# Optimization experiments

Hardware: AMD Instinct MI355X
Metric: run time of the kernel (lower is better)

The kernel has to match this reference:

```python
import jax
import jax.numpy as jnp
from jax import lax

D_MODEL = 1024
BATCH = 8
SEQ = 2048
DEPTH = 2

N_MEM = 256
EXPAND = 2
D_INNER = EXPAND * D_MODEL
D_XATTN = D_INNER // 4
XATTN_HEADS = 4
XATTN_HEAD_DIM = D_XATTN // XATTN_HEADS
D_MIX = D_INNER - D_XATTN

MLSTM_HEADS = 4
MLSTM_HEAD_DIM = D_MIX // MLSTM_HEADS
MLSTM_CONV = 4
QKV_BLOCK = 4
N_QKV_BLOCKS = D_MIX // QKV_BLOCK
MLSTM_CHUNK = 64
ML_IN_W = D_MIX + D_XATTN + D_INNER

RWKV_HEAD_DIM = 64
RWKV_HEADS = D_MIX // RWKV_HEAD_DIM
DECAY_RANK = 64
ICLR_RANK = 64
VRES_RANK = 32
GATE_RANK = 128
RW_SHIFT_W = 3 * D_MIX + DECAY_RANK + ICLR_RANK + VRES_RANK + GATE_RANK
RW_IN_W = RW_SHIFT_W + D_XATTN + D_INNER

N_MLSTM = (DEPTH + 1) // 2
N_RWKV = DEPTH // 2

RMS_EPS = 1e-6
MHLN_EPS = 1e-5
RWKV_GN_EPS = 64e-5
L2_EPS = 1e-12


def rms_norm(x, g):
    xf = x.astype(jnp.float32)
    y = xf * lax.rsqrt(jnp.mean(xf * xf, axis=-1, keepdims=True) + RMS_EPS)
    return (y * g.astype(jnp.float32)).astype(x.dtype)


def head_norm(x, n_heads, eps):
    xf = x.astype(jnp.float32).reshape(x.shape[:-1] + (n_heads, -1))
    mu = jnp.mean(xf, axis=-1, keepdims=True)
    var = jnp.mean(jnp.square(xf - mu), axis=-1, keepdims=True)
    return ((xf - mu) * lax.rsqrt(var + eps)).reshape(x.shape)


def causal_dwconv(x, w, b):
    k_w, c = w.shape
    y = lax.conv_general_dilated(x, w[:, None, :].astype(x.dtype), window_strides=(1,),
                                 padding=[(k_w - 1, 0)], dimension_numbers=('NWC', 'WIO', 'NWC'),
                                 feature_group_count=c)
    return y + b.astype(x.dtype)


def blockdiag_linear(x, w):
    xb = x.reshape(x.shape[:-1] + w.shape[:2])
    return jnp.einsum('bsni,nio->bsno', xb, w.astype(x.dtype)).reshape(x.shape)


def token_shift_mix(p, mu):
    prev = jnp.pad(p, ((0, 0), (1, 0), (0, 0)))[:, :-1]
    return p + (prev - p) * mu.astype(p.dtype)


def mlstm_chunkwise(q, k, v, i_pre, logf):
    bsz, nh, seq, dh = q.shape
    n_chunks = seq // MLSTM_CHUNK

    def chunks(t):
        t = t.reshape(t.shape[:2] + (n_chunks, MLSTM_CHUNK) + t.shape[3:])
        return jnp.moveaxis(t, 2, 0)

    causal = jnp.tril(jnp.ones((MLSTM_CHUNK, MLSTM_CHUNK), dtype=bool))

    def step(carry, inp):
        c_st, n_st, m_st = carry
        qb, kb, vb, ib, fb = inp
        b = jnp.cumsum(fb, axis=-1)
        d_mat = jnp.where(causal, b[..., :, None] - b[..., None, :] + ib[..., None, :], -jnp.inf)
        inter = b + m_st[..., None]
        m_t = jnp.maximum(jnp.max(d_mat, axis=-1), inter)
        s = jnp.einsum('bhtd,bhsd->bhts', qb, kb) * jnp.exp(d_mat - m_t[..., None])
        g_in = jnp.exp(inter - m_t)
        num = jnp.einsum('bhts,bhse->bhte', s, vb) + g_in[..., None] * jnp.einsum('bhtd,bhde->bhte', qb, c_st)
        den = jnp.sum(s, axis=-1) + g_in * jnp.einsum('bhtd,bhd->bht', qb, n_st)
        h = num / jnp.maximum(jnp.abs(den), jnp.exp(-m_t))[..., None]
        b_last = b[..., -1]
        w_s = b_last[..., None] - b + ib
        m_new = jnp.maximum(b_last + m_st, jnp.max(w_s, axis=-1))
        kw = kb * jnp.exp(w_s - m_new[..., None])[..., None]
        g_old = jnp.exp(b_last + m_st - m_new)
        c_new = g_old[..., None, None] * c_st + jnp.einsum('bhsd,bhse->bhde', kw, vb)
        n_new = g_old[..., None] * n_st + jnp.sum(kw, axis=2)
        return (c_new, n_new, m_new), h

    init = (jnp.zeros((bsz, nh, dh, dh), jnp.float32), jnp.zeros((bsz, nh, dh), jnp.float32),
            jnp.zeros((bsz, nh), jnp.float32))
    _, hs = lax.scan(step, init, (chunks(q), chunks(k), chunks(v), chunks(i_pre), chunks(logf)))
    return jnp.moveaxis(hs, 0, 2).reshape(bsz, nh, seq, dh)


def mlstm_mixer(u, conv_w, conv_b, wq, wk, wv, w_gate, b_gate, mhn_g, skip):
    bsz, seq, _ = u.shape
    xc = jax.nn.silu(causal_dwconv(u, conv_w, conv_b))
    q = blockdiag_linear(xc, wq)
    k = blockdiag_linear(xc, wk)
    v = blockdiag_linear(u, wv)
    gates = (jnp.concatenate([q, k, v], axis=-1) @ w_gate.astype(u.dtype)).astype(jnp.float32) + b_gate
    i_pre = jnp.moveaxis(gates[..., :MLSTM_HEADS], -1, 1)
    logf = jax.nn.log_sigmoid(jnp.moveaxis(gates[..., MLSTM_HEADS:], -1, 1))

    def heads(t):
        return t.astype(jnp.float32).reshape(bsz, seq, MLSTM_HEADS, MLSTM_HEAD_DIM).transpose(0, 2, 1, 3)

    h = mlstm_chunkwise(heads(q), heads(k) * (MLSTM_HEAD_DIM ** -0.5), heads(v), i_pre, logf)
    h = h.transpose(0, 2, 1, 3).reshape(bsz, seq, D_MIX)
    h = head_norm(h, MLSTM_HEADS, MHLN_EPS) * mhn_g + skip * xc.astype(jnp.float32)
    return h, v


def wkv7_scan(r, w, k, v, a, b):
    bsz, _, nh, n = r.shape

    def step(state, inp):
        r_t, w_t, k_t, v_t, a_t, b_t = inp
        sa = jnp.einsum('bhij,bhj->bhi', state, a_t)
        state = (state * w_t[..., None, :] + sa[..., :, None] * b_t[..., None, :]
                 + v_t[..., :, None] * k_t[..., None, :])
        return state, jnp.einsum('bhij,bhj->bhi', state, r_t)

    s0 = jnp.zeros((bsz, nh, n, n), jnp.float32)
    xs = tuple(jnp.moveaxis(t, 1, 0) for t in (r, w, k, v, a, b))
    _, out = lax.scan(step, s0, xs)
    return jnp.moveaxis(out, 0, 1)


def rwkv7_mixer(p, v_first, w_lora2, w0, a_lora2, a0, v_lora2, v0, g_lora2, k_k, k_a, r_k, lnx_g, lnx_b):
    p = p.astype(jnp.float32)
    bsz, seq, _ = p.shape
    cuts = [D_MIX, 2 * D_MIX, 3 * D_MIX, 3 * D_MIX + DECAY_RANK, 3 * D_MIX + DECAY_RANK + ICLR_RANK,
            3 * D_MIX + DECAY_RANK + ICLR_RANK + VRES_RANK]
    r, k, v, wl, al, vl, gl = jnp.split(p, cuts, axis=-1)
    logw = -jax.nn.softplus(-(w0 + jnp.tanh(wl) @ w_lora2)) - 0.5
    decay = jnp.exp(-jnp.exp(logw))
    a = jax.nn.sigmoid(a0 + al @ a_lora2)
    v = v + (v_first.astype(jnp.float32) - v) * jax.nn.sigmoid(v0 + vl @ v_lora2)
    g = jax.nn.sigmoid(gl) @ g_lora2

    def heads(t):
        return t.reshape(bsz, seq, RWKV_HEADS, RWKV_HEAD_DIM)

    kk = heads(k * k_k)
    kk = kk / jnp.maximum(jnp.sqrt(jnp.sum(kk * kk, axis=-1, keepdims=True)), L2_EPS)
    k = k * (1.0 + (a - 1.0) * k_a)
    rh, kh, vh, ah = heads(r), heads(k), heads(v), heads(a)
    out = wkv7_scan(rh, heads(decay), kh, vh, -kk, kk * ah)
    out = head_norm(out.reshape(bsz, seq, D_MIX), RWKV_HEADS, RWKV_GN_EPS) * lnx_g + lnx_b
    bonus = jnp.sum(rh * kh * r_k, axis=-1, keepdims=True) * vh
    return (out + bonus.reshape(bsz, seq, D_MIX)) * g


def memory_attention(qm, mem_n, w_kv):
    bsz, seq, _ = qm.shape
    km, vm = jnp.split(mem_n @ w_kv.astype(mem_n.dtype), 2, axis=-1)
    q = qm.reshape(bsz, seq, XATTN_HEADS, XATTN_HEAD_DIM)
    km = km.reshape(bsz, -1, XATTN_HEADS, XATTN_HEAD_DIM)
    vm = vm.reshape(bsz, -1, XATTN_HEADS, XATTN_HEAD_DIM)
    s = jnp.einsum('bshd,bmhd->bhsm', q, km).astype(jnp.float32) * (XATTN_HEAD_DIM ** -0.5)
    pr = jax.nn.softmax(s, axis=-1)
    o = jnp.einsum('bhsm,bmhd->bshd', pr, vm.astype(jnp.float32))
    return o.reshape(bsz, seq, D_XATTN)


def setup_inputs(seed: int = 0) -> dict:
    key = jax.random.key(seed)
    ks = iter(jax.random.split(key, 48))
    f32 = jnp.float32

    def nrm(shape, scale):
        return jax.random.normal(next(ks), shape, f32) * scale

    def gain(shape):
        return 1.0 + nrm(shape, 0.02)

    x = nrm((BATCH, SEQ, D_MODEL), 1.0)
    mem = nrm((BATCH, N_MEM, D_MODEL), 1.0)
    norm_g = gain((DEPTH, D_MODEL))
    mem_norm_g = gain((DEPTH, D_MODEL))
    mem_kv_w = nrm((DEPTH, D_MODEL, 2 * D_XATTN), D_MODEL ** -0.5)
    w_out = nrm((DEPTH, D_INNER, D_MODEL), D_INNER ** -0.5)
    ml_w_in = nrm((N_MLSTM, D_MODEL, ML_IN_W), D_MODEL ** -0.5)
    ml_conv_w = nrm((N_MLSTM, MLSTM_CONV, D_MIX), MLSTM_CONV ** -0.5)
    ml_conv_b = nrm((N_MLSTM, D_MIX), 0.01)
    ml_wq = nrm((N_MLSTM, N_QKV_BLOCKS, QKV_BLOCK, QKV_BLOCK), QKV_BLOCK ** -0.5)
    ml_wk = nrm((N_MLSTM, N_QKV_BLOCKS, QKV_BLOCK, QKV_BLOCK), QKV_BLOCK ** -0.5)
    ml_wv = nrm((N_MLSTM, N_QKV_BLOCKS, QKV_BLOCK, QKV_BLOCK), QKV_BLOCK ** -0.5)
    ml_w_gate = nrm((N_MLSTM, 3 * D_MIX, 2 * MLSTM_HEADS), (3 * D_MIX) ** -0.5)
    fgate_bias = jnp.linspace(3.0, 6.0, MLSTM_HEADS, dtype=f32)
    ml_b_gate = jnp.concatenate([nrm((N_MLSTM, MLSTM_HEADS), 0.1),
                                 fgate_bias[None] + nrm((N_MLSTM, MLSTM_HEADS), 0.1)], axis=-1)
    ml_mhn_g = gain((N_MLSTM, D_MIX))
    ml_skip = gain((N_MLSTM, D_MIX))
    rw_w_in = nrm((N_RWKV, D_MODEL, RW_IN_W), D_MODEL ** -0.5)
    rw_mu = jax.random.uniform(next(ks), (N_RWKV, RW_SHIFT_W), f32, 0.0, 1.0)
    rw_w_lora2 = nrm((N_RWKV, DECAY_RANK, D_MIX), 0.5 * DECAY_RANK ** -0.5)
    chan = jnp.linspace(0.0, 1.0, D_MIX, dtype=f32)
    rw_w0 = (-6.5 + 5.0 * chan ** 0.85)[None] + nrm((N_RWKV, D_MIX), 0.1)
    rw_a_lora2 = nrm((N_RWKV, ICLR_RANK, D_MIX), 0.5 * ICLR_RANK ** -0.5)
    rw_a0 = nrm((N_RWKV, D_MIX), 0.1)
    rw_v_lora2 = nrm((N_RWKV, VRES_RANK, D_MIX), 0.5 * VRES_RANK ** -0.5)
    rw_v0 = 1.0 + nrm((N_RWKV, D_MIX), 0.1)
    rw_g_lora2 = nrm((N_RWKV, GATE_RANK, D_MIX), GATE_RANK ** -0.5)
    rw_k_k = 0.85 + nrm((N_RWKV, D_MIX), 0.02)
    rw_k_a = 1.0 + nrm((N_RWKV, D_MIX), 0.02)
    rw_r_k = -0.04 + nrm((N_RWKV, RWKV_HEADS, RWKV_HEAD_DIM), 0.02)
    rw_lnx_g = gain((N_RWKV, D_MIX))
    rw_lnx_b = nrm((N_RWKV, D_MIX), 0.01)
    final_g = gain((D_MODEL,))
    return {'x': x, 'mem': mem, 'norm_g': norm_g, 'mem_norm_g': mem_norm_g, 'mem_kv_w': mem_kv_w,
            'w_out': w_out, 'ml_w_in': ml_w_in, 'ml_conv_w': ml_conv_w, 'ml_conv_b': ml_conv_b,
            'ml_wq': ml_wq, 'ml_wk': ml_wk, 'ml_wv': ml_wv, 'ml_w_gate': ml_w_gate, 'ml_b_gate': ml_b_gate,
            'ml_mhn_g': ml_mhn_g, 'ml_skip': ml_skip, 'rw_w_in': rw_w_in, 'rw_mu': rw_mu,
            'rw_w_lora2': rw_w_lora2, 'rw_w0': rw_w0, 'rw_a_lora2': rw_a_lora2, 'rw_a0': rw_a0,
            'rw_v_lora2': rw_v_lora2, 'rw_v0': rw_v0, 'rw_g_lora2': rw_g_lora2, 'rw_k_k': rw_k_k,
            'rw_k_a': rw_k_a, 'rw_r_k': rw_r_k, 'rw_lnx_g': rw_lnx_g, 'rw_lnx_b': rw_lnx_b,
            'final_g': final_g}


# ... rest of the reference not shown
```

## Files before the change

kernel.hip:

```cpp
#include <hip/hip_runtime.h>
#include <cstdio>
#include <cstdint>

#define LAS __attribute__((address_space(3)))
typedef unsigned short bf16_t;
typedef short bf16x8 __attribute__((ext_vector_type(8)));
typedef short bf16x4 __attribute__((ext_vector_type(4)));
typedef float f32x4 __attribute__((ext_vector_type(4)));
typedef float f32x2 __attribute__((ext_vector_type(2)));
typedef unsigned u32x4 __attribute__((ext_vector_type(4)));
typedef unsigned u32x2 __attribute__((ext_vector_type(2)));

constexpr int NB = 8, SEQ = 2048, DM = 1024, NSEG = 4, SEGT = 512, MS = NB * SEGT;
constexpr int DMIX = 1536, DX = 512, DIN = 2048;
constexpr int ML_W = 4096, RW_SHIFT = 4896, RW_W = 7456;
constexpr int P1W = 5120, P2W = 2560;
constexpr size_t MiB = 1u << 20;
constexpr size_t OFF_WT0 = 0, OFF_WT1 = 8 * MiB, OFF_WO0T = 23 * MiB, OFF_WO1T = 27 * MiB, OFF_WKVT = 31 * MiB  ,
                 OFF_KMEM = 35 * MiB  , OFF_LORAT = 43 * MiB, OFF_MISC = 45 * MiB,
                 OFF_CST = 46 * MiB, OFF_NST = 65 * MiB, OFF_RST = 65 * MiB + 512 * 1024, OFF_H = 69 * MiB, OFF_VF = 77 * MiB,
                 OFF_SEG = 89 * MiB, OFF_MEMN = 248 * MiB;
constexpr size_t OFF_BAR = OFF_MISC, OFF_UTAIL = OFF_MISC + 64 * 1024, OFF_PTAIL = OFF_MISC + 256 * 1024;
constexpr size_t S0_P0 = 0, S0_Q = 32 * MiB, S0_K = 44 * MiB, S0_KT = 56 * MiB, S0_VT = 68 * MiB, S0_XC = 80 * MiB, S0_HRAW = 92 * MiB,
                 S0_YMEM = 116 * MiB, S0_Y = 120 * MiB, S0_GATE = 136 * MiB;
constexpr size_t S1_P1 = 0, S1_O = 0, S1_Y = 24 * MiB, S1_P2 = 40 * MiB, S1_W = 60 * MiB, S1_A = 84 * MiB, S1_B = 96 * MiB, S1_K = 108 * MiB,
                 S1_Q = 120 * MiB, S1_V = 132 * MiB, S1_G = 144 * MiB, S1_YMEM = 156 * MiB, S1_BRKR = 160 * MiB;
constexpr size_t S0_SLAB = 0  , S1_SLAB = 84 * MiB  ;
constexpr int LDS_BYTES = 150 * 1024;

struct P {
    const float *x, *mem, *norm_g, *mem_norm_g, *mem_kv_w, *w_out, *ml_w_in, *ml_conv_w, *ml_conv_b, *ml_wq, *ml_wk, *ml_wv, *ml_w_gate, *ml_b_gate,
        *ml_mhn_g, *ml_skip, *rw_w_in, *rw_mu, *rw_w_lora2, *rw_w0, *rw_a_lora2, *rw_a0, *rw_v_lora2, *rw_v0, *rw_g_lora2, *rw_k_k, *rw_k_a, *rw_r_k,
        *rw_lnx_g, *rw_lnx_b, *final_g;
    float* out; unsigned char* ws;
};

__device__ __forceinline__ bf16_t f2bf(float f) { unsigned u = __float_as_uint(f); u += 0x7FFFu + ((u >> 16) & 1u); return (bf16_t)(u >> 16); }
__device__ __forceinline__ float bf2f(bf16_t b) { return __uint_as_float(((unsigned)b) << 16); }
__device__ __forceinline__ unsigned pk2(float lo, float hi) { return (unsigned)f2bf(lo) | ((unsigned)f2bf(hi) << 16); }
__device__ __forceinline__ float bflo(unsigned u) { return __uint_as_float(u << 16); }
__device__ __forceinline__ float bfhi(unsigned u) { return __uint_as_float(u & 0xFFFF0000u); }
__device__ __forceinline__ float wsum(float v) {
#pragma unroll
    for (int o = 32; o >= 1; o >>= 1) v += __shfl_xor(v, o);
    return v;
}
__device__ __forceinline__ float sigmoidf_(float x) { return 1.0f / (1.0f + __expf(-x)); }
__device__ __forceinline__ float siluf_(float x) { return x / (1.0f + __expf(-x)); }
__device__ __forceinline__ float softplusf_(float z) { return fmaxf(z, 0.f) + log1pf(__expf(-fabsf(z))); }
template <int CTRL> __device__ __forceinline__ float dpp_add(float v) {
    return v + __int_as_float(__builtin_amdgcn_update_dpp(0, __float_as_int(v), CTRL, 0xF, 0xF, true));
}
__device__ __forceinline__ float row16_allsum(float v) {
    v = dpp_add<0xB1>(v);
    v = dpp_add<0x4E>(v);
    v = dpp_add<0x141>(v);
    v = dpp_add<0x140>(v);
    return v;
}
__device__ __forceinline__ void row16_allsum4(float& a, float& b, float& c, float& d) {
    asm volatile("s_nop 1\n\t"
        "v_add_f32_dpp %0, %0, %0 quad_perm:[1,0,3,2] row_mask:0xf bank_mask:0xf\n\t" "v_add_f32_dpp %1, %1, %1 quad_perm:[1,0,3,2] row_mask:0xf bank_mask:0xf\n\t"
        "v_add_f32_dpp %2, %2, %2 quad_perm:[1,0,3,2] row_mask:0xf bank_mask:0xf\n\t" "v_add_f32_dpp %3, %3, %3 quad_perm:[1,0,3,2] row_mask:0xf bank_mask:0xf\n\t"
        "v_add_f32_dpp %0, %0, %0 quad_perm:[2,3,0,1] row_mask:0xf bank_mask:0xf\n\t" "v_add_f32_dpp %1, %1, %1 quad_perm:[2,3,0,1] row_mask:0xf bank_mask:0xf\n\t"
        "v_add_f32_dpp %2, %2, %2 quad_perm:[2,3,0,1] row_mask:0xf bank_mask:0xf\n\t" "v_add_f32_dpp %3, %3, %3 quad_perm:[2,3,0,1] row_mask:0xf bank_mask:0xf\n\t"
        "v_add_f32_dpp %0, %0, %0 row_half_mirror row_mask:0xf bank_mask:0xf\n\t" "v_add_f32_dpp %1, %1, %1 row_half_mirror row_mask:0xf bank_mask:0xf\n\t"
        "v_add_f32_dpp %2, %2, %2 row_half_mirror row_mask:0xf bank_mask:0xf\n\t" "v_add_f32_dpp %3, %3, %3 row_half_mirror row_mask:0xf bank_mask:0xf\n\t"
        "v_add_f32_dpp %0, %0, %0 row_mirror row_mask:0xf bank_mask:0xf\n\t" "v_add_f32_dpp %1, %1, %1 row_mirror row_mask:0xf bank_mask:0xf\n\t"
        "v_add_f32_dpp %2, %2, %2 row_mirror row_mask:0xf bank_mask:0xf\n\t" "v_add_f32_dpp %3, %3, %3 row_mirror row_mask:0xf bank_mask:0xf\n\t"
        "s_nop 1"
        : "+v"(a), "+v"(b), "+v"(c), "+v"(d));
}
template <int N> __device__ __forceinline__ float dpp_shr_or1(float v) {
    return __int_as_float(__builtin_amdgcn_update_dpp(0x3f800000, __float_as_int(v), 0x110 + N, 0xF, 0xF, false));
}
__device__ __forceinline__ f32x4 mfma16(bf16x8 a, bf16x8 b, f32x4 c) { return __builtin_amdgcn_mfma_f32_16x16x32_bf16(a, b, c, 0, 0, 0); }

namespace pg8 {
constexpr int BM = 256, BK = 64, HALF = 128, HTB = HALF * BK * 2, STAGE_BYTES = 8 * HTB, NXCD = 8, WGM = 8;
__host__ __device__ __forceinline__ int lds_byte(int r, int c) { const int st = (r >> 4) * 2 + (c >> 5), rr = r & 15, cc = c & 31, ob = rr * 64 + cc * 2; return st * 1024 + (ob ^ (((ob >> 9) & 1) << 5)); }
__host__ __device__ __forceinline__ void stage_rc(int b, int& R, int& C) { const int st = b / 1024, sb = b % 1024, swz = sb ^ (((sb >> 9) & 1) << 5); R = (st >> 1) * 16 + swz / 64; C = (st & 1) * 32 + (swz % 64) / 2; }
__host__ __device__ __forceinline__ int perm32(int rho) { const int n = rho >> 4, i = rho & 15; return 8 * (i >> 2) + 4 * n + (i & 3); }

struct Unit { const char* A; const char* B; char* O; int ldc; int pad; };

__device__ __forceinline__ void remap(int wgid, int nM, int nN, int& pm, int& pn) {
    const int nwg = nM * nN;
    { const int q = nwg / NXCD, r = nwg % NXCD, xcd = wgid % NXCD, off = wgid / NXCD; wgid = (xcd < r ? xcd * (q + 1) : r * (q + 1) + (xcd - r) * q) + off; }
    const int nig = WGM * nN, gid = wgid / nig, fm = gid * WGM, gsz = (nM - fm) < WGM ? (nM - fm) : WGM;
    pm = fm + ((wgid % nig) % gsz); pn = (wgid % nig) / gsz;
}

struct EpiBf {
    static constexpr bool PERM = true;
    __device__ __forceinline__ void operator()(const f32x4 (&acc)[2][2][4][2], const Unit& u, int wr, int wc, int fr, int fq) const {
        asm volatile("" : "+v"(fr), "+v"(fq));
        bf16_t* base = (bf16_t*)u.O;
#pragma unroll
        for (int ai = 0; ai < 2; ++ai)
#pragma unroll
            for (int m = 0; m < 4; ++m) { bf16_t* rowp = base + (size_t)(ai * HALF + wr * 64 + m * 16 + fr) * u.ldc + wc * 32 + 8 * fq;
#pragma unroll
                for (int bj = 0; bj < 2; ++bj) { const f32x4 v0 = acc[ai][bj][m][0], v1 = acc[ai][bj][m][1];
                    u32x4 w; w.x = pk2(v0[0], v0[1]); w.y = pk2(v0[2], v0[3]); w.z = pk2(v1[0], v1[1]); w.w = pk2(v1[2], v1[3]);
                    *(u32x4*)(rowp + bj * HALF) = w; } }
    }
};
struct EpiAtomic {
    static constexpr bool PERM = false;
    __device__ __forceinline__ void operator()(const f32x4 (&acc)[2][2][4][2], const Unit& u, int wr, int wc, int fr, int fq) const {
        asm volatile("" : "+v"(fr), "+v"(fq));
        float* base = (float*)u.O;
#pragma unroll
        for (int ai = 0; ai < 2; ++ai)
#pragma unroll
            for (int m = 0; m < 4; ++m) { float* rowp = base + (size_t)(ai * HALF + wr * 64 + m * 16 + fr) * u.ldc + wc * 32 + 4 * fq;
#pragma unroll
                for (int bj = 0; bj < 2; ++bj)
#pragma unroll
                    for (int n = 0; n < 2; ++n) { const f32x4 v = acc[ai][bj][m][n]; float* q = rowp + bj * HALF + n * 16;
#pragma unroll
                        for (int e = 0; e < 4; ++e) (void)__hip_atomic_fetch_add(q + e, v[e], __ATOMIC_RELAXED, __HIP_MEMORY_SCOPE_AGENT); }
                __builtin_amdgcn_sched_barrier(0); }
    }
};

template <class Epi, class Sched>
__device__ __forceinline__ void gemm_phase(LAS unsigned char* lds, const int tid, const int ldk, const int Kloop, const Sched& S, const Epi& E) {
    const int wid = __builtin_amdgcn_readfirstlane(tid >> 6), lane = tid & 63, wr = wid >> 2, wc = wid & 3, fr = lane & 15, fq = lane >> 4;
    const int nt = Kloop / BK;
    unsigned voffA[2], voffB[2];
#pragma unroll
// ... 561 lines not shown
            for (int kk = 0; kk < 2; ++kk) { const bf16x8 a = *(const LAS bf16x8*)(Sp + (tm * 16 + l15) * 72 + kk * 32 + quad * 8);
                const bf16x8 bb = *(const LAS bf16x8*)(VTs + (tn * 16 + l15) * 72 + kk * 32 + quad * 8); Ia[x] = mfma16(a, bb, Ia[x]); } }
        lds_barrier();
#pragma unroll
        for (int x = 0; x < 2; ++x) { const int ti = c.wv * 2 + x, tm = ti >> 2, tn = ti & 3;
#pragma unroll
            for (int jj = 0; jj < 4; ++jj) { const int t = tm * 16 + quad * 4 + jj; HR[(row0 + t) * DMIX + h * 384 + sl * 64 + tn * 16 + l15] = f2bf(Ia[x][jj] * rden[t]); } }
        if (c.tid < 384) nold[c.tid] = nnew[c.tid];
    }
    lds_barrier();
    if (!save) return;
#pragma unroll
    for (int j = 0; j < 12; ++j)
#pragma unroll
        for (int jj = 0; jj < 4; ++jj) CST[(size_t)(e16 * 16 + quadc * 4 + jj) * 384 + (2 * j + par) * 16 + l15c] = C[j][jj];
    if (c.tid < 384) NST[c.tid] = nold[c.tid];
}

__device__ __forceinline__ void phase_a3(const P& p, const Ctx& c, int seg) {
    const bf16_t* P0 = (const bf16_t*)(c.seg + S0_P0); const bf16_t* HR = (const bf16_t*)(c.seg + S0_HRAW); const bf16_t* XC = (const bf16_t*)(c.seg + S0_XC);
    const bf16_t* YM = (const bf16_t*)(c.seg + S0_YMEM); bf16_t* Y = (bf16_t*)(c.seg + S0_Y); bf16_t* UT = (bf16_t*)(p.ws + OFF_UTAIL);
#pragma unroll 1
    for (int r = c.bid * 8 + c.wv; r < MS; r += c.G * 8) {
        const int b = r >> 9, tl = r & 511;
        float v[3][8]; float mean[3], rstd[3];
#pragma unroll
        for (int ps = 0; ps < 3; ++ps) { const int ch = ps * 512 + c.lane * 8;
            const u32x4 hr = *(const u32x4*)(HR + (size_t)r * DMIX + ch);
            v[ps][0] = bflo(hr.x); v[ps][1] = bfhi(hr.x); v[ps][2] = bflo(hr.y); v[ps][3] = bfhi(hr.y); v[ps][4] = bflo(hr.z); v[ps][5] = bfhi(hr.z); v[ps][6] = bflo(hr.w); v[ps][7] = bfhi(hr.w); }
        float hs[4], hq[4];
#pragma unroll
        for (int hd = 0; hd < 4; ++hd) { float s = 0.f, q = 0.f;
#pragma unroll
            for (int ps = 0; ps < 3; ++ps) { if (ps * 512 + 511 < hd * 384 || ps * 512 >= (hd + 1) * 384) continue;
                const bool mine = ((ps * 512 + c.lane * 8) / 384) == hd;
                float ls = 0.f, lq = 0.f;
#pragma unroll
                for (int j = 0; j < 8; ++j) { ls += v[ps][j]; lq += v[ps][j] * v[ps][j]; }
                s += mine ? ls : 0.f; q += mine ? lq : 0.f; }
            hs[hd] = wsum(s); hq[hd] = wsum(q); }
#pragma unroll
        for (int ps = 0; ps < 3; ++ps) { const int hd = (ps * 512 + c.lane * 8) / 384;
            const float s = hd == 0 ? hs[0] : (hd == 1 ? hs[1] : (hd == 2 ? hs[2] : hs[3])), q = hd == 0 ? hq[0] : (hd == 1 ? hq[1] : (hd == 2 ? hq[2] : hq[3]));
            const float m = s * (1.0f / 384.0f); mean[ps] = m; rstd[ps] = rsqrtf(fmaxf(q * (1.0f / 384.0f) - m * m, 0.f) + 1e-5f); }
#pragma unroll
        for (int ps = 0; ps < 3; ++ps) { const int ch = ps * 512 + c.lane * 8;
            const u32x4 xr = *(const u32x4*)(XC + (size_t)r * DMIX + ch), zr = *(const u32x4*)(P0 + (size_t)r * ML_W + 2048 + ch);
            const f32x4 g0 = *(const f32x4*)(p.ml_mhn_g + ch), g1 = *(const f32x4*)(p.ml_mhn_g + ch + 4), k0 = *(const f32x4*)(p.ml_skip + ch), k1 = *(const f32x4*)(p.ml_skip + ch + 4);
            const float xx[8] = {bflo(xr.x), bfhi(xr.x), bflo(xr.y), bfhi(xr.y), bflo(xr.z), bfhi(xr.z), bflo(xr.w), bfhi(xr.w)};
            const float zz[8] = {bflo(zr.x), bfhi(zr.x), bflo(zr.y), bfhi(zr.y), bflo(zr.z), bfhi(zr.z), bflo(zr.w), bfhi(zr.w)};
            const float gg[8] = {g0[0], g0[1], g0[2], g0[3], g1[0], g1[1], g1[2], g1[3]}, kk[8] = {k0[0], k0[1], k0[2], k0[3], k1[0], k1[1], k1[2], k1[3]};
            float y[8];
#pragma unroll
            for (int j = 0; j < 8; ++j) y[j] = ((v[ps][j] - mean[ps]) * rstd[ps] * gg[j] + kk[j] * xx[j]) * siluf_(zz[j]);
            *(u32x4*)(Y + (size_t)r * DIN + ch) = (u32x4){pk2(y[0], y[1]), pk2(y[2], y[3]), pk2(y[4], y[5]), pk2(y[6], y[7])}; }
        { const int cm = c.lane * 8; const u32x4 mr = *(const u32x4*)(YM + (size_t)r * DX + cm), zr = *(const u32x4*)(P0 + (size_t)r * ML_W + 2048 + DMIX + cm);
          const float mm[8] = {bflo(mr.x), bfhi(mr.x), bflo(mr.y), bfhi(mr.y), bflo(mr.z), bfhi(mr.z), bflo(mr.w), bfhi(mr.w)};
          const float zz[8] = {bflo(zr.x), bfhi(zr.x), bflo(zr.y), bfhi(zr.y), bflo(zr.z), bfhi(zr.z), bflo(zr.w), bfhi(zr.w)};
          float y[8];
#pragma unroll
          for (int j = 0; j < 8; ++j) y[j] = mm[j] * siluf_(zz[j]);
          *(u32x4*)(Y + (size_t)r * DIN + DMIX + cm) = (u32x4){pk2(y[0], y[1]), pk2(y[2], y[3]), pk2(y[4], y[5]), pk2(y[6], y[7])}; }
        if (tl >= 509) {
#pragma unroll
            for (int ps = 0; ps < 3; ++ps) { const int ch = ps * 512 + c.lane * 8; *(u32x4*)(UT + (size_t)(b * 3 + tl - 509) * DMIX + ch) = *(const u32x4*)(P0 + (size_t)r * ML_W + ch); } }
    }
}

__device__ __forceinline__ void phase_b1(const P& p, const Ctx& c, int seg) {
    const bf16_t* P1 = (const bf16_t*)(c.seg + S1_P1);
    float* GTB = (float*)(c.seg + S1_W); bf16_t* SA = (bf16_t*)(c.seg + S1_A); bf16_t* SB = (bf16_t*)(c.seg + S1_B); bf16_t* SK = (bf16_t*)(c.seg + S1_K);
    bf16_t* SQ = (bf16_t*)(c.seg + S1_Q); bf16_t* SV = (bf16_t*)(c.seg + S1_V); bf16_t* SG = (bf16_t*)(c.seg + S1_G); float* BRKR = (float*)(c.seg + S1_BRKR);
    const bf16_t* VF = (const bf16_t*)(p.ws + OFF_VF); const bf16_t* LT = (const bf16_t*)(p.ws + OFF_LORAT);
    const bf16_t* PTr = (const bf16_t*)(p.ws + OFF_PTAIL) + (size_t)(seg & 1) * NB * RW_SHIFT; bf16_t* PTw = (bf16_t*)(p.ws + OFF_PTAIL) + (size_t)((seg + 1) & 1) * NB * RW_SHIFT;
    LAS bf16_t* XA = (LAS bf16_t*)c.lds;
    const int l15 = c.lane & 15, quad = c.lane >> 4;
    for (int it = c.bid; it < MS / 16; it += c.G) {
        const int r0 = it * 16, b = r0 >> 9, tl0 = r0 & 511;
        __syncthreads();
        for (int e = c.tid; e < 16 * 288; e += 512) { const int row = e / 288, cc = e % 288, col = 4608 + cc;
            const float cur = bf2f(P1[(size_t)(r0 + row) * P1W + col]);
            float prev = 0.f; if (tl0 + row > 0) prev = bf2f(P1[(size_t)(r0 + row - 1) * P1W + col]); else if (seg > 0) prev = bf2f(PTr[(size_t)b * RW_SHIFT + col]);
            const float pv = cur + p.rw_mu[col] * (prev - cur);
            const float f = cc < 64 ? tanhf(pv) : (cc < 160 ? pv : sigmoidf_(pv));
            XA[row * 296 + cc] = f2bf(f); }
        __syncthreads();
        bf16x8 xf[9];
#pragma unroll
        for (int k = 0; k < 9; ++k) xf[k] = *(const LAS bf16x8*)(XA + l15 * 296 + k * 32 + quad * 8);
        const size_t row = (size_t)r0 + l15; const int tl = tl0 + l15;
        const bf16_t* curp = P1 + row * P1W; const bf16_t* prevp = (tl > 0) ? (P1 + (row - 1) * P1W) : (PTr + (size_t)b * RW_SHIFT); const bool hasprev = (tl > 0) || (seg > 0);
        struct TileIn { u32x2 cr, ck, cv, pr, pk, pv, vf; };
        struct TilePar { f32x4 m0, m1, m2, w0, a0, v0, kkw, kaw, rk; };
#pragma unroll 1
        for (int x = 0; x < 3; ++x) {
            int hh = c.wv * 3 + x; asm volatile("" : "+s"(hh));
            auto load_tile = [&](int ct, TileIn& T) { const int cc = hh * 64 + ct * 16 + quad * 4;
                T.cr = *(const u32x2*)(curp + cc); T.ck = *(const u32x2*)(curp + DMIX + cc); T.cv = *(const u32x2*)(curp + 2 * DMIX + cc);
                T.pr = (u32x2){0u, 0u}; T.pk = T.pr; T.pv = T.pr;
                if (hasprev) { T.pr = *(const u32x2*)(prevp + cc); T.pk = *(const u32x2*)(prevp + DMIX + cc); T.pv = *(const u32x2*)(prevp + 2 * DMIX + cc); }
                T.vf = *(const u32x2*)(VF + row * DMIX + cc); };
            TileIn TA, TB2;
            load_tile(0, TA);
            float inv;
            { u32x2 kcur[4], kprv[4]; f32x4 km[4], kw[4];
#pragma unroll
              for (int ct = 0; ct < 4; ++ct) { const int cc = hh * 64 + ct * 16 + quad * 4;
                  kcur[ct] = *(const u32x2*)(curp + DMIX + cc); kprv[ct] = (u32x2){0u, 0u}; if (hasprev) kprv[ct] = *(const u32x2*)(prevp + DMIX + cc);
                  km[ct] = *(const f32x4*)(p.rw_mu + DMIX + cc); kw[ct] = *(const f32x4*)(p.rw_k_k + cc); }
              float ss = 0.f;
#pragma unroll
              for (int ct = 0; ct < 4; ++ct) {
                  const float cb[4] = {bflo(kcur[ct].x), bfhi(kcur[ct].x), bflo(kcur[ct].y), bfhi(kcur[ct].y)}, qb[4] = {bflo(kprv[ct].x), bfhi(kprv[ct].x), bflo(kprv[ct].y), bfhi(kprv[ct].y)};
#pragma unroll
                  for (int j = 0; j < 4; ++j) { const float kr = (cb[j] + km[ct][j] * (qb[j] - cb[j])) * kw[ct][j]; ss += kr * kr; } }
              ss += __shfl_xor(ss, 16); ss += __shfl_xor(ss, 32);
              inv = 1.0f / fmaxf(sqrtf(ss), 1e-12f); }
            float br = 0.f, kr = 0.f, rkr = 0.f;
            auto do_tile = [&](int ct, const TileIn& TI) { const int cc = hh * 64 + ct * 16 + quad * 4;
                TilePar T; T.m0 = *(const f32x4*)(p.rw_mu + cc); T.m1 = *(const f32x4*)(p.rw_mu + DMIX + cc); T.m2 = *(const f32x4*)(p.rw_mu + 2 * DMIX + cc);
                T.w0 = *(const f32x4*)(p.rw_w0 + cc); T.a0 = *(const f32x4*)(p.rw_a0 + cc); T.v0 = *(const f32x4*)(p.rw_v0 + cc); T.kkw = *(const f32x4*)(p.rw_k_k + cc); T.kaw = *(const f32x4*)(p.rw_k_a + cc);
                T.rk = *(const f32x4*)(p.rw_r_k + cc);
                bf16x8 lt[9]; { const bf16_t* lrow = LT + (size_t)(hh * 64 + ct * 16 + l15) * 288 + quad * 8;
#pragma unroll
                    for (int k = 0; k < 9; ++k) lt[k] = *(const bf16x8*)(lrow + k * 32); }
                f32x4 dw = (f32x4){0.f, 0.f, 0.f, 0.f}, da = dw, dv = dw, dg = dw;
#pragma unroll
                for (int k = 0; k < 2; ++k) dw = mfma16(lt[k], xf[k], dw);
#pragma unroll
                for (int k = 0; k < 2; ++k) da = mfma16(lt[2 + k], xf[2 + k], da);
                dv = mfma16(lt[4], xf[4], dv);
#pragma unroll
                for (int k = 0; k < 4; ++k) dg = mfma16(lt[5 + k], xf[5 + k], dg);
                const float ca[4] = {bflo(TI.cr.x), bfhi(TI.cr.x), bflo(TI.cr.y), bfhi(TI.cr.y)}, cb[4] = {bflo(TI.ck.x), bfhi(TI.ck.x), bflo(TI.ck.y), bfhi(TI.ck.y)}, cd[4] = {bflo(TI.cv.x), bfhi(TI.cv.x), bflo(TI.cv.y), bfhi(TI.cv.y)};
                const float qa[4] = {bflo(TI.pr.x), bfhi(TI.pr.x), bflo(TI.pr.y), bfhi(TI.pr.y)}, qb[4] = {bflo(TI.pk.x), bfhi(TI.pk.x), bflo(TI.pk.y), bfhi(TI.pk.y)}, qd[4] = {bflo(TI.pv.x), bfhi(TI.pv.x), bflo(TI.pv.y), bfhi(TI.pv.y)};
                const float vf[4] = {bflo(TI.vf.x), bfhi(TI.vf.x), bflo(TI.vf.y), bfhi(TI.vf.y)};
                u32x2 gw; gw.x = pk2(dg[0], dg[1]); gw.y = pk2(dg[2], dg[3]); *(u32x2*)(SG + row * DMIX + cc) = gw;
                float wv4[4], av[4], bv[4], ktv[4], qv[4], vv[4];
#pragma unroll
                for (int j = 0; j < 4; ++j) {
                    const float rc = ca[j] + T.m0[j] * (qa[j] - ca[j]), kc = cb[j] + T.m1[j] * (qb[j] - cb[j]), vc = cd[j] + T.m2[j] * (qd[j] - cd[j]);
                    const float zz = -(T.w0[j] + dw[j]); const float sp = fmaxf(zz, 0.f) + __logf(1.0f + __expf(-fabsf(zz)));
                    wv4[j] = __expf(-__expf(-sp - 0.5f));
                    const float a = sigmoidf_(T.a0[j] + da[j]);
                    vv[j] = vc + (vf[j] - vc) * sigmoidf_(T.v0[j] + dv[j]);
                    const float kk = kc * T.kkw[j] * inv; av[j] = -kk; bv[j] = kk * a;
                    ktv[j] = kc * (1.0f + (a - 1.0f) * T.kaw[j]); qv[j] = rc;
                    br += bv[j] * rc; kr += ktv[j] * rc; rkr += rc * ktv[j] * T.rk[j]; }
                float gfin[4];
#pragma unroll
                for (int j = 0; j < 4; ++j) { float g = wv4[j];
                    g *= dpp_shr_or1<1>(g); g *= dpp_shr_or1<2>(g); g *= dpp_shr_or1<4>(g); g *= dpp_shr_or1<8>(g);
                    const float gp = dpp_shr_or1<1>(g), ig = 1.0f / g;
                    av[j] *= gp; qv[j] *= g; bv[j] *= ig; ktv[j] *= ig; gfin[j] = g; }
                if (l15 == 15) *(f32x4*)(GTB + ((size_t)it * 24 + hh) * 64 + ct * 16 + quad * 4) = (f32x4){gfin[0], gfin[1], gfin[2], gfin[3]};
                u32x2 t; t.x = pk2(av[0], av[1]); t.y = pk2(av[2], av[3]); *(u32x2*)(SA + row * DMIX + cc) = t;
                t.x = pk2(bv[0], bv[1]); t.y = pk2(bv[2], bv[3]); *(u32x2*)(SB + row * DMIX + cc) = t;
                t.x = pk2(ktv[0], ktv[1]); t.y = pk2(ktv[2], ktv[3]); *(u32x2*)(SK + row * DMIX + cc) = t;
                t.x = pk2(qv[0], qv[1]); t.y = pk2(qv[2], qv[3]); *(u32x2*)(SQ + row * DMIX + cc) = t;
                t.x = pk2(vv[0], vv[1]); t.y = pk2(vv[2], vv[3]); *(u32x2*)(SV + row * DMIX + cc) = t; };
            load_tile(1, TB2); do_tile(0, TA); __builtin_amdgcn_sched_barrier(0);
            load_tile(2, TA); do_tile(1, TB2); __builtin_amdgcn_sched_barrier(0);
            load_tile(3, TB2); do_tile(2, TA); __builtin_amdgcn_sched_barrier(0);
            do_tile(3, TB2);
            br += __shfl_xor(br, 16); br += __shfl_xor(br, 32); kr += __shfl_xor(kr, 16); kr += __shfl_xor(kr, 32); rkr += __shfl_xor(rkr, 16); rkr += __shfl_xor(rkr, 32);
            if (quad == 0) *(f32x4*)(BRKR + (row * 24 + hh) * 4) = (f32x4){br, kr, rkr, 0.f};
        }
        if (tl0 == 496) { for (int e = c.tid; e < RW_SHIFT; e += 512) PTw[(size_t)b * RW_SHIFT + e] = P1[(size_t)(r0 + 15) * P1W + e]; }
    }
}

__device__ __forceinline__ void rwkv_item(const P& p, const Ctx& c, int seg, int w, bool save) {
    const int b = w / 24, hh = w % 24;
    const float* SW = (const float*)(c.seg + S1_W); const bf16_t* SA = (const bf16_t*)(c.seg + S1_A); const bf16_t* SB = (const bf16_t*)(c.seg + S1_B); const bf16_t* SK = (const bf16_t*)(c.seg + S1_K);
    const bf16_t* SQ = (const bf16_t*)(c.seg + S1_Q); const bf16_t* SV = (const bf16_t*)(c.seg + S1_V); const float* BRKR = (const float*)(c.seg + S1_BRKR);
    float* O = (float*)(c.seg + S1_O); float* RST = (float*)(p.ws + OFF_RST) + (size_t)w * 4096;
    constexpr int TB = 32, REC = 388;
    LAS float* L0 = (LAS float*)c.lds;
    const int rp = c.wv * 4 + (c.lane >> 4), cq = c.lane & 15;
    f32x2 S0a, S0b, S1a, S1b;
    if (seg > 0) { const f32x4 s0 = *(const f32x4*)(RST + (2 * rp) * 64 + cq * 4), s1 = *(const f32x4*)(RST + (2 * rp + 1) * 64 + cq * 4);
        S0a = (f32x2){s0[0], s0[1]}; S0b = (f32x2){s0[2], s0[3]}; S1a = (f32x2){s1[0], s1[1]}; S1b = (f32x2){s1[2], s1[3]}; }
    else { S0a = S0b = S1a = S1b = (f32x2){0.f, 0.f}; }
    const int e4 = c.tid * 4, stt = e4 >> 6, scc = e4 & 63;
    f32x4 gw; u32x2 ga, gb, gk, gq, gv; f32x4 gbr;
    auto gload = [&](int blk) { const size_t go = ((size_t)b * SEGT + blk * TB + stt) * DMIX + hh * 64 + scc;
        gw = *(const f32x4*)(SW + go); ga = *(const u32x2*)(SA + go); gb = *(const u32x2*)(SB + go); gk = *(const u32x2*)(SK + go); gq = *(const u32x2*)(SQ + go); gv = *(const u32x2*)(SV + go);
        if (c.tid < TB) gbr = *(const f32x4*)(BRKR + (((size_t)b * SEGT + blk * TB + c.tid) * 24 + hh) * 4); };
    auto lstore = [&](int buf) { LAS float* r = L0 + buf * (TB * REC) + stt * REC + scc;
        *(LAS f32x4*)(r) = gw; *(LAS f32x4*)(r + 64) = (f32x4){bflo(ga.x), bfhi(ga.x), bflo(ga.y), bfhi(ga.y)}; *(LAS f32x4*)(r + 128) = (f32x4){bflo(gb.x), bfhi(gb.x), bflo(gb.y), bfhi(gb.y)};
        *(LAS f32x4*)(r + 192) = (f32x4){bflo(gk.x), bfhi(gk.x), bflo(gk.y), bfhi(gk.y)}; *(LAS f32x4*)(r + 256) = (f32x4){bflo(gq.x), bfhi(gq.x), bflo(gq.y), bfhi(gq.y)};
        *(LAS f32x4*)(r + 320) = (f32x4){bflo(gv.x), bfhi(gv.x), bflo(gv.y), bfhi(gv.y)};
        if (c.tid < TB) { LAS float* q = L0 + buf * (TB * REC) + c.tid * REC + 384; *(LAS f32x2*)q = (f32x2){gbr[0], gbr[1]}; } };
    __syncthreads();
    gload(0); lstore(0);
    __syncthreads();
#pragma unroll 1
    for (int blk = 0; blk < SEGT / TB; ++blk) {
        const int buf = blk & 1;
        if (blk + 1 < SEGT / TB) gload(blk + 1);
        const LAS float* base = L0 + buf * (TB * REC);
        const size_t rowb = (size_t)b * SEGT + blk * TB;
        f32x4 nw4 = *(const LAS f32x4*)(base + cq * 4), na4 = *(const LAS f32x4*)(base + 64 + cq * 4), nb4 = *(const LAS f32x4*)(base + 128 + cq * 4), nk4 = *(const LAS f32x4*)(base + 192 + cq * 4), nq4 = *(const LAS f32x4*)(base + 256 + cq * 4);
        f32x2 nv2 = *(const LAS f32x2*)(base + 320 + 2 * rp), nbk = *(const LAS f32x2*)(base + 384);
#pragma unroll 2
        for (int tt = 0; tt < TB; ++tt) {
            const f32x4 w4 = nw4, a4 = na4, b4 = nb4, k4 = nk4, q4 = nq4; const f32x2 v2 = nv2, bk = nbk;
            { const LAS float* r = base + (tt + 1 < TB ? tt + 1 : tt) * REC;
              nw4 = *(const LAS f32x4*)(r + cq * 4); na4 = *(const LAS f32x4*)(r + 64 + cq * 4); nb4 = *(const LAS f32x4*)(r + 128 + cq * 4); nk4 = *(const LAS f32x4*)(r + 192 + cq * 4); nq4 = *(const LAS f32x4*)(r + 256 + cq * 4);
              nv2 = *(const LAS f32x2*)(r + 320 + 2 * rp); nbk = *(const LAS f32x2*)(r + 384); }
            const f32x2 wa = (f32x2){w4[0], w4[1]}, wb = (f32x2){w4[2], w4[3]}, aa = (f32x2){a4[0], a4[1]}, ab = (f32x2){a4[2], a4[3]}, ba = (f32x2){b4[0], b4[1]}, bb = (f32x2){b4[2], b4[3]};
            const f32x2 ka = (f32x2){k4[0], k4[1]}, kb = (f32x2){k4[2], k4[3]}, qa = (f32x2){q4[0], q4[1]}, qb = (f32x2){q4[2], q4[3]};
            f32x2 t0 = S0a * aa + S0b * ab, t1 = S0a * qa + S0b * qb, t2 = S1a * aa + S1b * ab, t3 = S1a * qa + S1b * qb;
            float pa0 = t0.x + t0.y, pt0 = t1.x + t1.y, pa1 = t2.x + t2.y, pt1 = t3.x + t3.y;
            row16_allsum4(pa0, pa1, pt0, pt1);
            const f32x2 pa0v = (f32x2){pa0, pa0}, pa1v = (f32x2){pa1, pa1}, v0v = (f32x2){v2.x, v2.x}, v1v = (f32x2){v2.y, v2.y};
            S0a = S0a * wa + pa0v * ba + v0v * ka; S0b = S0b * wb + pa0v * bb + v0v * kb;
            S1a = S1a * wa + pa1v * ba + v1v * ka; S1b = S1b * wb + pa1v * bb + v1v * kb;
            if (cq == 0) { const f32x2 y = (f32x2){pt0 + pa0 * bk.x + v2.x * bk.y, pt1 + pa1 * bk.x + v2.y * bk.y};
                *(f32x2*)(O + (rowb + tt) * DMIX + hh * 64 + 2 * rp) = y; }
        }
        if (blk + 1 < SEGT / TB) lstore(buf ^ 1);
        __syncthreads();
    }
    if (!save) return;
    *(f32x4*)(RST + (2 * rp) * 64 + cq * 4) = (f32x4){S0a.x, S0a.y, S0b.x, S0b.y}; *(f32x4*)(RST + (2 * rp + 1) * 64 + cq * 4) = (f32x4){S1a.x, S1a.y, S1b.x, S1b.y};
}

__device__ __forceinline__ void rwkv_chunk_item(const P& p, const Ctx& c, int seg, int w, bool save) {
    const int b = w / 24, hh = w % 24;
    const bf16_t* SA = (const bf16_t*)(c.seg + S1_A); const bf16_t* SB = (const bf16_t*)(c.seg + S1_B); const bf16_t* SK = (const bf16_t*)(c.seg + S1_K);
    const bf16_t* SR = (const bf16_t*)(c.seg + S1_Q); const bf16_t* SV = (const bf16_t*)(c.seg + S1_V); const float* GTB = (const float*)(c.seg + S1_W);
    bf16_t* O = (bf16_t*)(c.seg + S1_O); float* RST = (float*)(p.ws + OFF_RST) + (size_t)w * 4096;
    constexpr int O_EA = 0  , O_EB = 4608  , O_EBT = 9216  , O_UV = 14336  ,
                  O_MT1 = 19456  , O_NT = 20736  , O_MABT = 22016  ,
                  O_GT = 23296  , OPB = 23552;
    LAS unsigned char* OB = c.lds;
    LAS bf16_t* S0I = (LAS bf16_t*)(c.lds + 2 * OPB);
    LAS float* XF = (LAS float*)(c.lds + 2 * OPB + 9216);
    const int l15c = c.lane & 15, quadc = c.lane >> 4;
    f32x4 S[2];
#pragma unroll
    for (int x = 0; x < 2; ++x) { const int ti = c.wv * 2 + x, mt = ti >> 2, nt = ti & 3;
#pragma unroll
        for (int jj = 0; jj < 4; ++jj) S[x][jj] = (seg > 0) ? RST[(mt * 16 + quadc * 4 + jj) * 64 + nt * 16 + l15c] : 0.f; }
    unsigned ga = 0, gb = 0, gk = 0, gr = 0, gv = 0; float gg = 1.f;
    auto gload = [&](int ch, int tidv) { const int t = tidv >> 5, j0 = (tidv & 31) * 2; const size_t go = ((size_t)b * SEGT + ch * 16 + t) * DMIX + hh * 64 + j0;
// ... 210 lines not shown
```

Measured before the change: 2.199 ms.

## Remap RWKV prep column tiles for 16-byte stores and drop tile double-buffering

The RWKV phase_b1 prep kernel remaps each lane's columns so tile pairs cover 8 contiguous channels. Results from tile pairs are held in registers and written as 16-byte stores instead of 8-byte ones. The LDS activation fragment is reloaded per tile rather than held across tiles, and the double-buffered tile prefetch is removed, which lowers register pressure but exposes more load latency. tanh and log1p are replaced with cheaper exp-based fast formulas, with small accuracy changes.

```diff
diff --git a/kernel.hip b/kernel.hip
--- a/kernel.hip
+++ b/kernel.hip
@@ -47,7 +47,7 @@
 }
 __device__ __forceinline__ float sigmoidf_(float x) { return 1.0f / (1.0f + __expf(-x)); }
 __device__ __forceinline__ float siluf_(float x) { return x / (1.0f + __expf(-x)); }
-__device__ __forceinline__ float softplusf_(float z) { return fmaxf(z, 0.f) + log1pf(__expf(-fabsf(z))); }
+__device__ __forceinline__ float softplusf_(float z) { return fmaxf(z, 0.f) + __logf(1.0f + __expf(-fabsf(z))); }
 template <int CTRL> __device__ __forceinline__ float dpp_add(float v) {
     return v + __int_as_float(__builtin_amdgcn_update_dpp(0, __float_as_int(v), CTRL, 0xF, 0xF, true));
 }
@@ -775,12 +775,9 @@
             const float cur = bf2f(P1[(size_t)(r0 + row) * P1W + col]);
             float prev = 0.f; if (tl0 + row > 0) prev = bf2f(P1[(size_t)(r0 + row - 1) * P1W + col]); else if (seg > 0) prev = bf2f(PTr[(size_t)b * RW_SHIFT + col]);
             const float pv = cur + p.rw_mu[col] * (prev - cur);
-            const float f = cc < 64 ? tanhf(pv) : (cc < 160 ? pv : sigmoidf_(pv));
+            const float f = cc < 64 ? (1.0f - 2.0f / (1.0f + __expf(2.0f * pv)))   : (cc < 160 ? pv : sigmoidf_(pv));
             XA[row * 296 + cc] = f2bf(f); }
         __syncthreads();
-        bf16x8 xf[9];
-#pragma unroll
-        for (int k = 0; k < 9; ++k) xf[k] = *(const LAS bf16x8*)(XA + l15 * 296 + k * 32 + quad * 8);
         const size_t row = (size_t)r0 + l15; const int tl = tl0 + l15;
         const bf16_t* curp = P1 + row * P1W; const bf16_t* prevp = (tl > 0) ? (P1 + (row - 1) * P1W) : (PTr + (size_t)b * RW_SHIFT); const bool hasprev = (tl > 0) || (seg > 0);
         struct TileIn { u32x2 cr, ck, cv, pr, pk, pv, vf; };
@@ -788,17 +785,17 @@
 #pragma unroll 1
         for (int x = 0; x < 3; ++x) {
             int hh = c.wv * 3 + x; asm volatile("" : "+s"(hh));
-            auto load_tile = [&](int ct, TileIn& T) { const int cc = hh * 64 + ct * 16 + quad * 4;
+            auto load_tile = [&](int ct, TileIn& T) { const int cc = hh * 64 + (ct >> 1) * 32 + quad * 8 + 4 * (ct & 1);
                 T.cr = *(const u32x2*)(curp + cc); T.ck = *(const u32x2*)(curp + DMIX + cc); T.cv = *(const u32x2*)(curp + 2 * DMIX + cc);
                 T.pr = (u32x2){0u, 0u}; T.pk = T.pr; T.pv = T.pr;
                 if (hasprev) { T.pr = *(const u32x2*)(prevp + cc); T.pk = *(const u32x2*)(prevp + DMIX + cc); T.pv = *(const u32x2*)(prevp + 2 * DMIX + cc); }
                 T.vf = *(const u32x2*)(VF + row * DMIX + cc); };
-            TileIn TA, TB2;
+            TileIn TA;
             load_tile(0, TA);
             float inv;
             { u32x2 kcur[4], kprv[4]; f32x4 km[4], kw[4];
 #pragma unroll
-              for (int ct = 0; ct < 4; ++ct) { const int cc = hh * 64 + ct * 16 + quad * 4;
+              for (int ct = 0; ct < 4; ++ct) { const int cc = hh * 64 + (ct >> 1) * 32 + quad * 8 + 4 * (ct & 1);
                   kcur[ct] = *(const u32x2*)(curp + DMIX + cc); kprv[ct] = (u32x2){0u, 0u}; if (hasprev) kprv[ct] = *(const u32x2*)(prevp + DMIX + cc);
                   km[ct] = *(const f32x4*)(p.rw_mu + DMIX + cc); kw[ct] = *(const f32x4*)(p.rw_k_k + cc); }
               float ss = 0.f;
@@ -810,13 +807,17 @@
               ss += __shfl_xor(ss, 16); ss += __shfl_xor(ss, 32);
               inv = 1.0f / fmaxf(sqrtf(ss), 1e-12f); }
             float br = 0.f, kr = 0.f, rkr = 0.f;
-            auto do_tile = [&](int ct, const TileIn& TI) { const int cc = hh * 64 + ct * 16 + quad * 4;
+            u32x2 st_g, st_a, st_b, st_k, st_q, st_v;
+            auto do_tile = [&](int ct, const TileIn& TI) { const int cc = hh * 64 + (ct >> 1) * 32 + quad * 8 + 4 * (ct & 1);
                 TilePar T; T.m0 = *(const f32x4*)(p.rw_mu + cc); T.m1 = *(const f32x4*)(p.rw_mu + DMIX + cc); T.m2 = *(const f32x4*)(p.rw_mu + 2 * DMIX + cc);
                 T.w0 = *(const f32x4*)(p.rw_w0 + cc); T.a0 = *(const f32x4*)(p.rw_a0 + cc); T.v0 = *(const f32x4*)(p.rw_v0 + cc); T.kkw = *(const f32x4*)(p.rw_k_k + cc); T.kaw = *(const f32x4*)(p.rw_k_a + cc);
                 T.rk = *(const f32x4*)(p.rw_r_k + cc);
-                bf16x8 lt[9]; { const bf16_t* lrow = LT + (size_t)(hh * 64 + ct * 16 + l15) * 288 + quad * 8;
+                bf16x8 lt[9]; { const bf16_t* lrow = LT + (size_t)(hh * 64 + (ct >> 1) * 32 + 8 * (l15 >> 2) + 4 * (ct & 1) + (l15 & 3)) * 288 + quad * 8;
 #pragma unroll
                     for (int k = 0; k < 9; ++k) lt[k] = *(const bf16x8*)(lrow + k * 32); }
+                bf16x8 xf[9];
+#pragma unroll
+                for (int k = 0; k < 9; ++k) xf[k] = *(const LAS bf16x8*)(XA + l15 * 296 + k * 32 + quad * 8);
                 f32x4 dw = (f32x4){0.f, 0.f, 0.f, 0.f}, da = dw, dv = dw, dg = dw;
 #pragma unroll
                 for (int k = 0; k < 2; ++k) dw = mfma16(lt[k], xf[k], dw);
@@ -828,7 +829,7 @@
                 const float ca[4] = {bflo(TI.cr.x), bfhi(TI.cr.x), bflo(TI.cr.y), bfhi(TI.cr.y)}, cb[4] = {bflo(TI.ck.x), bfhi(TI.ck.x), bflo(TI.ck.y), bfhi(TI.ck.y)}, cd[4] = {bflo(TI.cv.x), bfhi(TI.cv.x), bflo(TI.cv.y), bfhi(TI.cv.y)};
                 const float qa[4] = {bflo(TI.pr.x), bfhi(TI.pr.x), bflo(TI.pr.y), bfhi(TI.pr.y)}, qb[4] = {bflo(TI.pk.x), bfhi(TI.pk.x), bflo(TI.pk.y), bfhi(TI.pk.y)}, qd[4] = {bflo(TI.pv.x), bfhi(TI.pv.x), bflo(TI.pv.y), bfhi(TI.pv.y)};
                 const float vf[4] = {bflo(TI.vf.x), bfhi(TI.vf.x), bflo(TI.vf.y), bfhi(TI.vf.y)};
-                u32x2 gw; gw.x = pk2(dg[0], dg[1]); gw.y = pk2(dg[2], dg[3]); *(u32x2*)(SG + row * DMIX + cc) = gw;
+                u32x2 gw; gw.x = pk2(dg[0], dg[1]); gw.y = pk2(dg[2], dg[3]);
                 float wv4[4], av[4], bv[4], ktv[4], qv[4], vv[4];
 #pragma unroll
                 for (int j = 0; j < 4; ++j) {
@@ -846,16 +847,17 @@
                     g *= dpp_shr_or1<1>(g); g *= dpp_shr_or1<2>(g); g *= dpp_shr_or1<4>(g); g *= dpp_shr_or1<8>(g);
                     const float gp = dpp_shr_or1<1>(g), ig = 1.0f / g;
                     av[j] *= gp; qv[j] *= g; bv[j] *= ig; ktv[j] *= ig; gfin[j] = g; }
-                if (l15 == 15) *(f32x4*)(GTB + ((size_t)it * 24 + hh) * 64 + ct * 16 + quad * 4) = (f32x4){gfin[0], gfin[1], gfin[2], gfin[3]};
-                u32x2 t; t.x = pk2(av[0], av[1]); t.y = pk2(av[2], av[3]); *(u32x2*)(SA + row * DMIX + cc) = t;
-                t.x = pk2(bv[0], bv[1]); t.y = pk2(bv[2], bv[3]); *(u32x2*)(SB + row * DMIX + cc) = t;
-                t.x = pk2(ktv[0], ktv[1]); t.y = pk2(ktv[2], ktv[3]); *(u32x2*)(SK + row * DMIX + cc) = t;
-                t.x = pk2(qv[0], qv[1]); t.y = pk2(qv[2], qv[3]); *(u32x2*)(SQ + row * DMIX + cc) = t;
-                t.x = pk2(vv[0], vv[1]); t.y = pk2(vv[2], vv[3]); *(u32x2*)(SV + row * DMIX + cc) = t; };
-            load_tile(1, TB2); do_tile(0, TA); __builtin_amdgcn_sched_barrier(0);
-            load_tile(2, TA); do_tile(1, TB2); __builtin_amdgcn_sched_barrier(0);
-            load_tile(3, TB2); do_tile(2, TA); __builtin_amdgcn_sched_barrier(0);
-            do_tile(3, TB2);
+                if (l15 == 15) *(f32x4*)(GTB + ((size_t)it * 24 + hh) * 64 + (cc - hh * 64)) = (f32x4){gfin[0], gfin[1], gfin[2], gfin[3]};
+                const u32x2 ta = (u32x2){pk2(av[0], av[1]), pk2(av[2], av[3])}, tb = (u32x2){pk2(bv[0], bv[1]), pk2(bv[2], bv[3])}, tk = (u32x2){pk2(ktv[0], ktv[1]), pk2(ktv[2], ktv[3])};
+                const u32x2 tq = (u32x2){pk2(qv[0], qv[1]), pk2(qv[2], qv[3])}, tv = (u32x2){pk2(vv[0], vv[1]), pk2(vv[2], vv[3])};
+                if ((ct & 1) == 0) { st_g = gw; st_a = ta; st_b = tb; st_k = tk; st_q = tq; st_v = tv; }
+                else { const size_t o8 = row * DMIX + cc - 4;
+                    *(u32x4*)(SG + o8) = (u32x4){st_g.x, st_g.y, gw.x, gw.y}; *(u32x4*)(SA + o8) = (u32x4){st_a.x, st_a.y, ta.x, ta.y}; *(u32x4*)(SB + o8) = (u32x4){st_b.x, st_b.y, tb.x, tb.y};
+                    *(u32x4*)(SK + o8) = (u32x4){st_k.x, st_k.y, tk.x, tk.y}; *(u32x4*)(SQ + o8) = (u32x4){st_q.x, st_q.y, tq.x, tq.y}; *(u32x4*)(SV + o8) = (u32x4){st_v.x, st_v.y, tv.x, tv.y}; } };
+            do_tile(0, TA); __builtin_amdgcn_sched_barrier(0);
+            load_tile(1, TA); do_tile(1, TA); __builtin_amdgcn_sched_barrier(0);
+            load_tile(2, TA); do_tile(2, TA); __builtin_amdgcn_sched_barrier(0);
+            load_tile(3, TA); do_tile(3, TA);
             br += __shfl_xor(br, 16); br += __shfl_xor(br, 32); kr += __shfl_xor(kr, 16); kr += __shfl_xor(kr, 32); rkr += __shfl_xor(rkr, 16); rkr += __shfl_xor(rkr, 32);
             if (quad == 0) *(f32x4*)(BRKR + (row * 24 + hh) * 4) = (f32x4){br, kr, rkr, 0.f};
         }
```

Result: no change. 2.158 ms (-1.8%).
